# Performance work log

Hardware: AMD Instinct MI355X
Metric: run time of the kernel (lower is better)

The kernel has to match this reference:

```python
"""One inference step of a hybrid decoder trunk (1 layer) for a prompt group and a sample group
sharing the same weights.

Layer (pre-RMSNorm, plain residual adds):
  xn = RMSNorm(h)
  z  = xn @ w_in  (single combined projection; columns partitioned among head groups)
      [ q (8x128) | k (8x128) | v (8x128) | g (1024) | u (1024) | vg (1024) ]
  retention head group (8 heads): rotary q/k, multi-scale decay gamma_h = 1 - 2^(-5-h),
      chunkwise-recurrent form (chunk 128), per-head RMS group norm, swish(g) gate -> 1024 ch
  chunk spatial-gating head group (8 groups x 128 ch): u*(W_s[g] vn + b[g]) inside 128-aligned chunks,
      W_s masked lower-triangular (diagonal included), vn = LayerNorm(gelu(vg)) -> 1024 ch
  h = h + concat(ret, gmlp) @ w_o
  ConvFFN: a = RMSNorm(h) @ w_up (2*D_FF), causal depthwise conv width 3 over positions,
      split -> silu(gate) * up -> @ w_down ; h = h + ffn
  per-layer embedding: h = h + (p[i] @ w_ple_proj) * sigmoid(RMSNorm(h) @ w_ple_gate)
Final RMSNorm.

Inputs:
  x_prompt (BATCH, SEQ, D_MODEL), x_sample (DEC_BATCH, DEC_SEQ, D_MODEL)
  p_prompt (DEPTH, BATCH, SEQ, 256), p_sample (DEPTH, DEC_BATCH, DEC_SEQ, 256)
  state_ret  (DEPTH, DEC_BATCH, RET_HEADS, RET_DK, RET_DV)  retention recurrent matrix state
  state_conv (DEPTH, DEC_BATCH, CONV_W-1, 2*D_FF)          last 2 up-projected rows of the ConvFFN
  weights with leading DEPTH axis, g_final (D_MODEL,)
Outputs (tuple):
  y_prompt          (BATCH, SEQ, D_MODEL)
  y_sample          (DEC_BATCH, DEC_SEQ, D_MODEL)
  ret_state_prompt  (DEPTH, BATCH, RET_HEADS, RET_DK, RET_DV)
  conv_state_prompt (DEPTH, BATCH, CONV_W-1, 2*D_FF)
  ret_state_sample  (DEPTH, DEC_BATCH, RET_HEADS, RET_DK, RET_DV)
  conv_state_sample (DEPTH, DEC_BATCH, CONV_W-1, 2*D_FF)
  gm_v_sample       (DEPTH, DEC_BATCH, DEC_SEQ, GM_WIDTH)  normalised v rows of the new chunk
"""
import math
import jax, jax.numpy as jnp
from jax import lax

D_MODEL = 2048
BATCH = 4
SEQ = 2048
DEPTH = 1
DEC_BATCH = 128
DEC_SEQ = 1
PAST_LEN = 16384

RET_HEADS = 8
RET_DK = 128
RET_DV = 128
RET_QK = RET_HEADS * RET_DK
RET_WIDTH = RET_HEADS * RET_DV
RET_CHUNK = 128
GM_GROUPS = 8
GM_GROUP_DIM = 128
GM_WIDTH = GM_GROUPS * GM_GROUP_DIM
GM_CHUNK = 128
MIX_WIDTH = RET_WIDTH + GM_WIDTH
IN_COLS = 2 * RET_QK + 2 * RET_WIDTH + 2 * GM_WIDTH
D_FF = 5632
CONV_W = 3
PLE_DIM = 256
ROPE_THETA = 10000.0
EPS = 1e-6


_SPLITS = [RET_QK, 2 * RET_QK, 2 * RET_QK + RET_WIDTH, 2 * RET_QK + 2 * RET_WIDTH,
           2 * RET_QK + 2 * RET_WIDTH + GM_WIDTH]


def _rmsnorm(x, g):
    x32 = x.astype(jnp.float32)
    y = x32 * lax.rsqrt(jnp.mean(x32 * x32, axis=-1, keepdims=True) + EPS)
    return (y * g.astype(jnp.float32)).astype(x.dtype)


def _layernorm(x, g, b):
    x32 = x.astype(jnp.float32)
    mu = jnp.mean(x32, axis=-1, keepdims=True)
    xc = x32 - mu
    y = xc * lax.rsqrt(jnp.mean(xc * xc, axis=-1, keepdims=True) + EPS)
    return (y * g.astype(jnp.float32) + b.astype(jnp.float32)).astype(x.dtype)


def _rope(x, pos):
    dh = x.shape[-1]
    half = dh // 2
    inv = ROPE_THETA ** (-jnp.arange(0, dh, 2, dtype=jnp.float32) / dh)
    ang = pos.astype(jnp.float32)[:, None] * inv[None, :]
    cos = jnp.cos(ang)[None, :, None, :]
    sin = jnp.sin(ang)[None, :, None, :]
    x1, x2 = x[..., :half], x[..., half:]
    return jnp.concatenate([x1 * cos - x2 * sin, x2 * cos + x1 * sin], axis=-1)


def _ret_chunk_len(L):
    if L % RET_CHUNK == 0:
        return RET_CHUNK
    if L < RET_CHUNK:
        return L
    return math.gcd(L, RET_CHUNK)


def _retention(q, k, v, S0):
    """Chunkwise-recurrent retention, exactly equal to S_t = gamma S_{t-1} + k_t v_t^T, o_t = q_t S_t.
    q, k: (B, L, H, DK) f32; v: (B, L, H, DV) f32; S0: (B, H, DK, DV) f32."""
    B, L, H, _ = q.shape
    c = _ret_chunk_len(L)
    n = L // c
    log_g = jnp.log1p(-jnp.exp2(-5.0 - jnp.arange(H, dtype=jnp.float32)))
    idx = jnp.arange(c, dtype=jnp.float32)
    diff = idx[:, None] - idx[None, :]
    dmask = jnp.where(diff >= 0, jnp.exp(log_g[:, None, None] * jnp.maximum(diff, 0.0)), 0.0)
    q_dec = jnp.exp(log_g[:, None] * (idx + 1.0))[..., None]
    k_dec = jnp.exp(log_g[:, None] * (c - 1.0 - idx))[..., None]
    c_dec = jnp.exp(log_g * c)[:, None, None]

    def to_chunks(t):
        return t.reshape(B, n, c, H, t.shape[-1]).transpose(1, 0, 3, 2, 4)

    def step(S, xs):
        qc, kc, vc = xs
        sc = jnp.einsum('bhid,bhjd->bhij', qc, kc) * dmask
        o = (jnp.einsum('bhij,bhje->bhie', sc, vc)
             + jnp.einsum('bhid,bhde->bhie', qc * q_dec, S))
        S = S * c_dec + jnp.einsum('bhjd,bhje->bhde', kc * k_dec, vc)
        return S, o

    S, o = lax.scan(step, S0, (to_chunks(q), to_chunks(k), to_chunks(v)))
    o = o.transpose(1, 0, 3, 2, 4).reshape(B, L, H, -1)
    return o, S


def _chunk_spatial(vn, ws, bs):
    """Per-group causal position mixing inside 128-aligned chunks.
    vn: (B, L, GM_WIDTH); ws: (G, C, C); bs: (G, C). Position within chunk = t mod C."""
    B, L, C = vn.shape
    c = L if L <= GM_CHUNK else GM_CHUNK
    Lp = -(-L // c) * c
    if Lp != L:
        vn = jnp.pad(vn, ((0, 0), (0, Lp - L), (0, 0)))
    n = Lp // c
    vr = vn.reshape(B, n, c, GM_GROUPS, GM_GROUP_DIM)
    mask = jnp.tril(jnp.ones((c, c), dtype=bool))
    wm = jnp.where(mask[None], ws[:, :c, :c], 0.0).astype(vn.dtype)
    out = jnp.einsum('gts,bnsgd->bntgd', wm, vr) + bs[:, :c].T.astype(vn.dtype)[None, None, :, :, None]
    return out.reshape(B, Lp, C)[:, :L]


def _layer(h, p, pos, S0, conv_buf, g_attn, w_in, gm_ln_g, gm_ln_b, gm_ws, gm_bs, w_o,
           g_ffn, w_up, conv_w, conv_b, w_down, g_ple, w_ple_gate, w_ple_proj):
    B, L, _ = h.shape
    dt = h.dtype
    xn = _rmsnorm(h, g_attn)
    z = xn @ w_in
    q, k, v, g, u, vg = jnp.split(z, _SPLITS, axis=-1)
    q = _rope(q.reshape(B, L, RET_HEADS, RET_DK).astype(jnp.float32), pos)
    k = _rope(k.reshape(B, L, RET_HEADS, RET_DK).astype(jnp.float32), pos) * (RET_DK ** -0.5)
    v = v.reshape(B, L, RET_HEADS, RET_DV).astype(jnp.float32)
    o, S_new = _retention(q, k, v, S0.astype(jnp.float32))
    o = o * lax.rsqrt(jnp.mean(o * o, axis=-1, keepdims=True) + EPS)
    ret_out = o.reshape(B, L, RET_WIDTH).astype(dt) * jax.nn.silu(g)
    u = jax.nn.gelu(u)
    vn = _layernorm(jax.nn.gelu(vg), gm_ln_g, gm_ln_b)
    gm_out = u * _chunk_spatial(vn, gm_ws, gm_bs)
    h = h + jnp.concatenate([ret_out, gm_out], axis=-1) @ w_o
    a = _rmsnorm(h, g_ffn) @ w_up
    a_ext = jnp.concatenate([conv_buf.astype(dt), a], axis=1)
    ac = (a_ext[:, 0:L] * conv_w[0] + a_ext[:, 1:L + 1] * conv_w[1]
          + a_ext[:, 2:L + 2] * conv_w[2] + conv_b)
    gate, up = jnp.split(ac, 2, axis=-1)
    h = h + (jax.nn.silu(gate) * up) @ w_down
    conv_new = a_ext[:, -(CONV_W - 1):]
    h = h + (p.astype(dt) @ w_ple_proj) * jax.nn.sigmoid(_rmsnorm(h, g_ple) @ w_ple_gate)
    return h, S_new, conv_new, vn


def setup_inputs(seed: int = 0) -> dict:
    key = jax.random.key(seed)
    ks = jax.random.split(key, 24)
    f32 = jnp.float32
    nrm = lambda k, shp, s: jax.random.normal(k, shp, f32) * s
    return {
        "x_prompt": nrm(ks[0], (BATCH, SEQ, D_MODEL), 1.0),
        "x_sample": nrm(ks[1], (DEC_BATCH, DEC_SEQ, D_MODEL), 1.0),
        "p_prompt": nrm(ks[2], (DEPTH, BATCH, SEQ, PLE_DIM), 1.0),
        "p_sample": nrm(ks[3], (DEPTH, DEC_BATCH, DEC_SEQ, PLE_DIM), 1.0),
        "state_ret": nrm(ks[4], (DEPTH, DEC_BATCH, RET_HEADS, RET_DK, RET_DV), 0.3),
        "state_conv": nrm(ks[5], (DEPTH, DEC_BATCH, CONV_W - 1, 2 * D_FF), 1.0),
        "g_attn": 1.0 + nrm(ks[6], (DEPTH, D_MODEL), 0.02),
        "w_in": nrm(ks[7], (DEPTH, D_MODEL, IN_COLS), D_MODEL ** -0.5),
        "gm_ln_g": 1.0 + nrm(ks[8], (DEPTH, GM_WIDTH), 0.02),
        "gm_ln_b": nrm(ks[9], (DEPTH, GM_WIDTH), 0.02),
        "gm_ws": nrm(ks[10], (DEPTH, GM_GROUPS, GM_CHUNK, GM_CHUNK), GM_CHUNK ** -0.5),
        "gm_bs": 1.0 + nrm(ks[11], (DEPTH, GM_GROUPS, GM_CHUNK), 0.02),
        "w_o": nrm(ks[12], (DEPTH, MIX_WIDTH, D_MODEL), MIX_WIDTH ** -0.5),
        "g_ffn": 1.0 + nrm(ks[13], (DEPTH, D_MODEL), 0.02),
        "w_up": nrm(ks[14], (DEPTH, D_MODEL, 2 * D_FF), D_MODEL ** -0.5),
        "conv_w": nrm(ks[15], (DEPTH, CONV_W, 2 * D_FF), CONV_W ** -0.5),
        "conv_b": nrm(ks[16], (DEPTH, 2 * D_FF), 0.02),
        "w_down": nrm(ks[17], (DEPTH, D_FF, D_MODEL), D_FF ** -0.5),
        "g_ple": 1.0 + nrm(ks[18], (DEPTH, D_MODEL), 0.02),
        "w_ple_gate": nrm(ks[19], (DEPTH, D_MODEL, D_MODEL), D_MODEL ** -0.5),
        "w_ple_proj": nrm(ks[20], (DEPTH, PLE_DIM, D_MODEL), PLE_DIM ** -0.5),
        "g_final": 1.0 + nrm(ks[21], (D_MODEL,), 0.02),
    }


def reference(x_prompt, x_sample, p_prompt, p_sample, state_ret, state_conv,
              g_attn, w_in, gm_ln_g, gm_ln_b, gm_ws, gm_bs, w_o, g_ffn, w_up, conv_w, conv_b,
              w_down, g_ple, w_ple_gate, w_ple_proj, g_final):
    Bp, Lp, _ = x_prompt.shape
    Bs, Ls, _ = x_sample.shape
    pos_p = jnp.arange(Lp, dtype=jnp.int32)
    pos_s = PAST_LEN + jnp.arange(Ls, dtype=jnp.int32)
    hp, hs = x_prompt, x_sample
    ret_p, conv_p, ret_s, conv_s, gmv_s = [], [], [], [], []
    for i in range(DEPTH):
        w = (g_attn[i], w_in[i], gm_ln_g[i], gm_ln_b[i], gm_ws[i], gm_bs[i], w_o[i],
             g_ffn[i], w_up[i], conv_w[i], conv_b[i], w_down[i], g_ple[i], w_ple_gate[i], w_ple_proj[i])
        S0p = jnp.zeros((Bp, RET_HEADS, RET_DK, RET_DV), jnp.float32)
        cb0p = jnp.zeros((Bp, CONV_W - 1, 2 * D_FF), x_prompt.dtype)
        hp, Sp, cp, _ = _layer(hp, p_prompt[i], pos_p, S0p, cb0p, *w)
        hs, Ss, cs, vs = _layer(hs, p_sample[i], pos_s, state_ret[i], state_conv[i], *w)
        ret_p.append(Sp.astype(state_ret.dtype))
        conv_p.append(cp.astype(state_conv.dtype))
        ret_s.append(Ss.astype(state_ret.dtype))
        conv_s.append(cs.astype(state_conv.dtype))
        gmv_s.append(vs)
    y_prompt = _rmsnorm(hp, g_final)
    y_sample = _rmsnorm(hs, g_final)
    return (y_prompt, y_sample, jnp.stack(ret_p), jnp.stack(conv_p),
            jnp.stack(ret_s), jnp.stack(conv_s), jnp.stack(gmv_s))
```

## Files before the change

### kernel.hip

```cpp
#include <hip/hip_runtime.h>
#include <hip/hip_cooperative_groups.h>
#include <cstdio>
#include <cstdint>
#include <cmath>
namespace cg = cooperative_groups;

#ifndef MK_N_LAUNCHES
#define MK_N_LAUNCHES 1
#endif

namespace pg8 {
#define PG8_LAS __attribute__((address_space(3)))
typedef unsigned short bf16_t;
typedef short bf16x8 __attribute__((ext_vector_type(8)));
typedef float f32x4 __attribute__((ext_vector_type(4)));
typedef unsigned u32x4 __attribute__((ext_vector_type(4)));
constexpr int BM = 256, BK = 64, HALF = 128, HTB = HALF * BK * 2  , STAGE_BYTES = 8 * HTB, NXCD = 8, WGM = 8;

__host__ __device__ __forceinline__ int lds_byte(int r, int c) { const int st = (r >> 4) * 2 + (c >> 5), rr = r & 15, cc = c & 31, ob = rr * 64 + cc * 2; return st * 1024 + (ob ^ (((ob >> 9) & 1) << 5)); }
__host__ __device__ __forceinline__ void stage_rc(int b, int& R, int& C) { const int st = b / 1024, sb = b % 1024, swz = sb ^ (((sb >> 9) & 1) << 5); R = (st >> 1) * 16 + swz / 64; C = (st & 1) * 32 + (swz % 64) / 2; }
__host__ __device__ __forceinline__ int perm32(int rho) { const int n = rho >> 4, i = rho & 15; return 8 * (i >> 2) + 4 * n + (i & 3); }

struct Unit { int pm, pn; };
struct Gemm { const bf16_t* A; const bf16_t* Bt; int M, N, K; };
// ... 121 lines not shown
    if constexpr (!ALIGN_EPI) { if (wr == 0) PG8_BAR; }
    PG8_BAR;
    if constexpr (Epi::AFTER_DRAIN) { E.fused(acc, cur, wr, wc, fr, fq, lds, wid, lane); S.done(cur); }
#undef PG8_SA
#undef PG8_SB
#undef PG8_STAGE
#undef PG8_LDA
#undef PG8_LDB
#undef PG8_MMA
#undef PG8_WAIT_V
#undef PG8_WAIT_L
#undef PG8_BAR
#undef PG8_SCHED
}
}

#define GAS __attribute__((address_space(1)))
#define LAS __attribute__((address_space(3)))
typedef unsigned short bf16;
typedef unsigned v4u __attribute__((ext_vector_type(4)));
typedef unsigned v2u __attribute__((ext_vector_type(2)));
typedef float f32x4 __attribute__((ext_vector_type(4)));
typedef float f32x2 __attribute__((ext_vector_type(2)));
typedef short bf16x8 __attribute__((ext_vector_type(8)));
#define XB_TMO      128
#define XB_XCNT(j)  (256  + 64 * (j))
#define XB_XSUB(j)  (1280 + 64 * (j))
#define XB_XGEN(j)  (2304 + 64 * (j))
#define XB_TOP      3328
#define XB_TOPGEN   3392
#define XCD_BAR_WORDS 3456
#define XB_SPIN_CAP (1u << 18)

__device__ __forceinline__ unsigned xb_ld(unsigned* p)              { return __hip_atomic_load(p, __ATOMIC_RELAXED, __HIP_MEMORY_SCOPE_AGENT); }
__device__ __forceinline__ unsigned xb_add(unsigned* p, unsigned v) { return __hip_atomic_fetch_add(p, v, __ATOMIC_RELAXED, __HIP_MEMORY_SCOPE_AGENT); }
__device__ __forceinline__ unsigned xb_xcc_id() { return (unsigned)__builtin_amdgcn_s_getreg((3 << 11) | 20) & 0xFu; }
#define XB_SPIN(cond, bar) do { unsigned _sp = 0; while (cond) { __builtin_amdgcn_s_sleep(1); \
    if ((++_sp & 255u) == 0u) { if (xb_ld(&(bar)[XB_TMO])) break; if (_sp > XB_SPIN_CAP) { atomicAdd(&(bar)[XB_TMO], 1u); break; } } } } while (0)

struct XcdBarrier {
    unsigned* bar; unsigned x;
    volatile LAS unsigned* st;
};

__device__ __forceinline__ XcdBarrier xcd_barrier_post(unsigned* bar, volatile LAS unsigned* st) {
    XcdBarrier b; b.bar = bar; b.x = xb_xcc_id(); b.st = st;
    if (threadIdx.x == 0) (void)xb_add(&bar[XB_XCNT(b.x)], 1u);
    return b;
}
__device__ __forceinline__ void xcd_barrier_complete(unsigned* bar, unsigned x, unsigned& nloc, unsigned& nx) {
    const unsigned G = gridDim.x * gridDim.y * gridDim.z;
    unsigned sum, cnt, mine, sp = 0u;
    for (;;) {
        sum = 0u; cnt = 0u; mine = 0u;
#pragma unroll
        for (unsigned j = 0; j < 16; ++j) { const unsigned c = xb_ld(&bar[XB_XCNT(j)]); sum += c; cnt += (c > 0u) ? 1u : 0u; mine = (j == x) ? c : mine; }
        if (sum == G) break;
        __builtin_amdgcn_s_sleep(1);
        if ((++sp & 255u) == 0u) { if (xb_ld(&bar[XB_TMO])) break; if (sp > XB_SPIN_CAP) { atomicAdd(&bar[XB_TMO], 1u); break; } }
    }
    nloc = mine > 0u ? mine : 1u; nx = cnt > 0u ? cnt : 1u;
}

__device__ __forceinline__ void xcd_barrier(const XcdBarrier& b) {
    asm volatile("s_waitcnt vmcnt(0)" ::: "memory");
    __syncthreads();
    if (threadIdx.x == 0) {
        unsigned* bar = b.bar;
        __builtin_amdgcn_s_waitcnt(0);
        unsigned nloc = b.st[0], nx = b.st[1];
        if (nloc == 0u) { xcd_barrier_complete(bar, b.x, nloc, nx); b.st[0] = nloc; b.st[1] = nx; }
        const unsigned old = xb_add(&bar[XB_XSUB(b.x)], 1u);
        const unsigned gen = old / nloc;
        if (old + 1u == (gen + 1u) * nloc) {
            __builtin_amdgcn_fence(__ATOMIC_RELEASE, "agent");
            asm volatile("s_waitcnt vmcnt(0)" ::: "memory");
            const unsigned og = xb_add(&bar[XB_TOP], 1u);
            const unsigned tg = og / nx;
            if (og + 1u == (tg + 1u) * nx) xb_add(&bar[XB_TOPGEN], 1u);
            else XB_SPIN(xb_ld(&bar[XB_TOPGEN]) == tg, bar);
            __builtin_amdgcn_fence(__ATOMIC_ACQUIRE, "agent");
            xb_add(&bar[XB_XGEN(b.x)], 1u);
            asm volatile("s_waitcnt vmcnt(0)" ::: "memory");
        } else {
            XB_SPIN(xb_ld(&bar[XB_XGEN(b.x)]) == gen, bar);
            __builtin_amdgcn_fence(__ATOMIC_ACQUIRE, "agent");
            asm volatile("s_waitcnt vmcnt(0)" ::: "memory");
        }
    }
    __syncthreads();
}

constexpr int MP = 8192, MS = 128, MT = MP + MS, D = 2048, NIN = 6144, NUP = 11264, DFF = 5632, PLE = 256, SEQ = 2048, NH = 8;
constexpr float EPS = 1e-6f;
constexpr int NPHASE = 10;
constexpr size_t MiB = 1u << 20;
constexpr size_t WS_BAR = 0, BAR_BYTES = 16384;
constexpr size_t WS_SS1 = 64 * 1024, WS_SS2 = 128 * 1024, WS_SS3 = 192 * 1024, WS_STATS = 256 * 1024;
constexpr size_t WS_ROPE = 1 * MiB, WS_ROPES = 2 * MiB;
constexpr size_t WS_WIN = 4 * MiB, WS_WO = 28 * MiB, WS_WUP = 36 * MiB, WS_WDN = 80 * MiB, WS_WG = 102 * MiB, WS_WP = 110 * MiB;
constexpr size_t WS_AB = 112 * MiB, WS_PB = 145 * MiB, WS_MIX = 150 * MiB, WS_Z = 183 * MiB, WS_ACT = 183 * MiB, WS_KV = 281 * MiB, WS_PP = 281 * MiB;
constexpr size_t WS_RAW = 313 * MiB, WS_AS = 335 * MiB, WS_END = 346 * MiB;
static_assert(WS_AB + (size_t)MT * D * 2 <= WS_PB && WS_PB + (size_t)MT * PLE * 2 <= WS_MIX && WS_MIX + (size_t)MT * D * 2 <= WS_Z, "ws map 1");
static_assert(WS_Z + (size_t)MT * NIN * 2 <= WS_KV && WS_ACT + (size_t)MT * DFF * 2 <= WS_KV && WS_KV + (size_t)512 * 16384 * 4 <= WS_RAW, "ws map 2");
static_assert(WS_RAW + (size_t)128 * 4 * NUP * 4 <= WS_AS && WS_AS + (size_t)MS * NUP * 4 <= WS_END && WS_PP + (size_t)MT * D * 4 <= WS_END, "ws map 3");
constexpr size_t O_RETP = 17039360, O_CONVP = 17563648, O_RETS = 17653760, O_CONVS = 34430976, O_GMV = 37314560, O_END = 37445632;
constexpr int LDS_BYTES = 147456, MISC_OFF = LDS_BYTES - 256;
constexpr int LDP = 136;
constexpr int TILE_B = 128 * LDP * 2;

struct Params { const float* in[22]; float* out; unsigned char* ws; float log2g[8]; float invf[64]; int ph_lo, ph_hi, use_cg, pad; };

#define LDS_WAIT() asm volatile("s_waitcnt lgkmcnt(0)" ::: "memory")
__device__ __forceinline__ float lo16(unsigned u) { return __uint_as_float(u << 16); }
__device__ __forceinline__ float hi16(unsigned u) { return __uint_as_float(u & 0xffff0000u); }
__device__ __forceinline__ float bf2f(bf16 b) { return __uint_as_float((unsigned)b << 16); }
__device__ __forceinline__ unsigned pk2(float lo, float hi) { return pg8::cvt_pk_bf16(lo, hi); }
__device__ __forceinline__ bf16 f2bf(float f) { return (bf16)(pg8::cvt_pk_bf16(f, 0.f) & 0xffffu); }
__device__ __forceinline__ float sigmoid_(float x) { return __builtin_amdgcn_rcpf(1.0f + __builtin_amdgcn_exp2f(-1.44269504089f * x)); }
__device__ __forceinline__ float silu_(float x) { return x * sigmoid_(x); }
__device__ __forceinline__ float gelu_(float x) { return x * sigmoid_(1.5957691216f * (x + 0.044715f * x * x * x)); }
__device__ __forceinline__ float wave_sum(float v) {
#pragma unroll
    for (int o = 1; o < 64; o <<= 1) v += __shfl_xor(v, o);
    return v;
}
__device__ __forceinline__ void atomic_addf(float* p, float v) { (void)__hip_atomic_fetch_add(p, v, __ATOMIC_RELAXED, __HIP_MEMORY_SCOPE_AGENT); }
template <int CTRL> __device__ __forceinline__ float dppf(float x) { return __int_as_float(__builtin_amdgcn_update_dpp(0, __float_as_int(x), CTRL, 0xf, 0xf, false)); }

using pg8::Unit;
struct EpiZ {
    static constexpr bool PERM = true, AFTER_DRAIN = false;
    bf16* Z;
    __device__ __forceinline__ void operator()(const f32x4 (&acc)[2][2][4][2], const Unit& u, int wr, int wc, int fr, int fq) const {
        const int row0 = u.pm * 256 + wr * 64 + fr, col0 = u.pn * 256 + wc * 32 + 8 * fq;
        const int mode = u.pn < 12 ? 0 : (u.pn < 16 ? 1 : 2);
#pragma unroll
        for (int ai = 0; ai < 2; ++ai)
#pragma unroll
            for (int m = 0; m < 4; ++m) { bf16* rowp = Z + (size_t)(row0 + ai * 128 + m * 16) * NIN + col0;
#pragma unroll
                for (int bj = 0; bj < 2; ++bj) { f32x4 v0 = acc[ai][bj][m][0], v1 = acc[ai][bj][m][1];
                    if (mode == 1) {
#pragma unroll
                        for (int j = 0; j < 4; ++j) { v0[j] = silu_(v0[j]); v1[j] = silu_(v1[j]); } }
                    else if (mode == 2) {
#pragma unroll
                        for (int j = 0; j < 4; ++j) { v0[j] = gelu_(v0[j]); v1[j] = gelu_(v1[j]); } }
                    v4u w; w.x = pk2(v0[0], v0[1]); w.y = pk2(v0[2], v0[3]); w.z = pk2(v1[0], v1[1]); w.w = pk2(v1[2], v1[3]);
                    *(v4u*)(rowp + bj * 128) = w; } }
    }
};
template <bool BASE_BF16> struct EpiRes {
    static constexpr bool PERM = false, AFTER_DRAIN = false;
    const float* base; bf16* hb; float* ss;
    __device__ __forceinline__ void operator()(const f32x4 (&acc)[2][2][4][2], const Unit& u, int wr, int wc, int fr, int fq) const {
        const int row0 = u.pm * 256 + wr * 64 + fr, col0 = u.pn * 256 + wc * 32 + 4 * fq;
        float sacc[2][4];
#pragma unroll
        for (int ai = 0; ai < 2; ++ai) {
            f32x4 bs[4][2][2];
#pragma unroll
            for (int m = 0; m < 4; ++m)
#pragma unroll
                for (int bj = 0; bj < 2; ++bj)
#pragma unroll
                    for (int n = 0; n < 2; ++n) { const size_t o_ = (size_t)(row0 + ai * 128 + m * 16) * D + col0 + bj * 128 + n * 16;
                        if (BASE_BF16) { const v2u w = *(const v2u*)(hb + o_); bs[m][bj][n] = (f32x4){lo16(w.x), hi16(w.x), lo16(w.y), hi16(w.y)}; }
                        else bs[m][bj][n] = *(const f32x4*)(base + o_); }
#pragma unroll
            for (int m = 0; m < 4; ++m) { const size_t off = (size_t)(row0 + ai * 128 + m * 16) * D + col0; float s = 0.f;
#pragma unroll
                for (int bj = 0; bj < 2; ++bj)
#pragma unroll
                    for (int n = 0; n < 2; ++n) { const f32x4 o = bs[m][bj][n] + acc[ai][bj][m][n];
                        v2u w; w.x = pk2(o[0], o[1]); w.y = pk2(o[2], o[3]); *(v2u*)(hb + off + bj * 128 + n * 16) = w;
                        s += (o[0] * o[0] + o[1] * o[1]) + (o[2] * o[2] + o[3] * o[3]); }
                s += __shfl_xor(s, 16); s += __shfl_xor(s, 32); sacc[ai][m] = s; }
            asm volatile("" ::: "memory"); }
        if (fq == 0) {
#pragma unroll
            for (int ai = 0; ai < 2; ++ai)
#pragma unroll
                for (int m = 0; m < 4; ++m) atomic_addf(ss + row0 + ai * 128 + m * 16, sacc[ai][m]); }
    }
};
struct EpiPP {
    static constexpr bool PERM = false, AFTER_DRAIN = false;
    bf16* pp;
    __device__ __forceinline__ void operator()(const f32x4 (&acc)[2][2][4][2], const Unit& u, int wr, int wc, int fr, int fq) const {
        const int row0 = u.pm * 256 + wr * 64 + fr, col0 = u.pn * 256 + wc * 32 + 4 * fq;
#pragma unroll
        for (int ai = 0; ai < 2; ++ai)
#pragma unroll
            for (int m = 0; m < 4; ++m) { bf16* rowp = pp + (size_t)(row0 + ai * 128 + m * 16) * D + col0;
#pragma unroll
                for (int bj = 0; bj < 2; ++bj)
#pragma unroll
                    for (int n = 0; n < 2; ++n) { const f32x4 v = acc[ai][bj][m][n]; v2u w; w.x = pk2(v[0], v[1]); w.y = pk2(v[2], v[3]); *(v2u*)(rowp + bj * 128 + n * 16) = w; } }
    }
};
struct EpiGate {
    static constexpr bool PERM = false, AFTER_DRAIN = false;
    const bf16* pp; const bf16* hb; float* h; const float* ss2; float* ss3;
    __device__ __forceinline__ void operator()(const f32x4 (&acc)[2][2][4][2], const Unit& u, int wr, int wc, int fr, int fq) const {
        const int row0 = u.pm * 256 + wr * 64 + fr, col0 = u.pn * 256 + wc * 32 + 4 * fq;
        float sacc[2][4];
#pragma unroll
        for (int ai = 0; ai < 2; ++ai)
#pragma unroll
            for (int mp = 0; mp < 2; ++mp) {
                f32x4 hv[2][2][2]; v2u pw[2][2][2]; float r2[2];
#pragma unroll
                for (int mm = 0; mm < 2; ++mm) { const int row = row0 + ai * 128 + (2 * mp + mm) * 16; r2[mm] = ss2[row];
#pragma unroll
                    for (int bj = 0; bj < 2; ++bj)
#pragma unroll
                        for (int n = 0; n < 2; ++n) { { const v2u hw = *(const v2u*)(hb + (size_t)row * D + col0 + bj * 128 + n * 16); hv[mm][bj][n] = (f32x4){lo16(hw.x), hi16(hw.x), lo16(hw.y), hi16(hw.y)}; } pw[mm][bj][n] = *(const v2u*)(pp + (size_t)row * D + col0 + bj * 128 + n * 16); } }
#pragma unroll
                for (int mm = 0; mm < 2; ++mm) { const int m = 2 * mp + mm; const size_t off = (size_t)(row0 + ai * 128 + m * 16) * D + col0; float s = 0.f;
                    const float rr = __builtin_amdgcn_rsqf(r2[mm] * (1.0f / D) + EPS);
#pragma unroll
                    for (int bj = 0; bj < 2; ++bj)
#pragma unroll
                        for (int n = 0; n < 2; ++n) { const v2u p2 = pw[mm][bj][n]; const f32x4 pv = {lo16(p2.x), hi16(p2.x), lo16(p2.y), hi16(p2.y)}; const f32x4 a = acc[ai][bj][m][n]; f32x4 o;
#pragma unroll
                            for (int j = 0; j < 4; ++j) o[j] = hv[mm][bj][n][j] + pv[j] * sigmoid_(rr * a[j]);
                            *(f32x4*)(h + off + bj * 128 + n * 16) = o; s += (o[0] * o[0] + o[1] * o[1]) + (o[2] * o[2] + o[3] * o[3]); }
                    s += __shfl_xor(s, 16); s += __shfl_xor(s, 32); sacc[ai][m] = s; }
                asm volatile("" ::: "memory"); }
        if (fq == 0) {
#pragma unroll
            for (int ai = 0; ai < 2; ++ai)
#pragma unroll
                for (int m = 0; m < 4; ++m) atomic_addf(ss3 + row0 + ai * 128 + m * 16, sacc[ai][m]); }
    }
};
struct EpiUp {
    static constexpr bool PERM = false, AFTER_DRAIN = false;
    bf16* act; float* raw; const float* ss1; const float* cw; const float* cb;
    __device__ __forceinline__ void operator()(const f32x4 (&acc)[2][2][4][2], const Unit& u, int wr, int wc, int fr, int fq) const {
        const int row0 = u.pm * 256 + wr * 64 + fr;
        float rs[2][4];
#pragma unroll
        for (int ai = 0; ai < 2; ++ai)
#pragma unroll
            for (int m = 0; m < 4; ++m) rs[ai][m] = __builtin_amdgcn_rsqf(ss1[row0 + ai * 128 + m * 16] * (1.0f / D) + EPS);
#pragma unroll
        for (int n = 0; n < 2; ++n) {
            const int cg_ = u.pn * 128 + wc * 32 + 16 * n + 4 * fq;
            const f32x4 w0g = *(const f32x4*)(cw + cg_), w1g = *(const f32x4*)(cw + NUP + cg_), w2g = *(const f32x4*)(cw + 2 * NUP + cg_), bg = *(const f32x4*)(cb + cg_);
            const f32x4 w0u = *(const f32x4*)(cw + DFF + cg_), w1u = *(const f32x4*)(cw + NUP + DFF + cg_), w2u = *(const f32x4*)(cw + 2 * NUP + DFF + cg_), bu = *(const f32x4*)(cb + DFF + cg_);
#pragma unroll
            for (int ai = 0; ai < 2; ++ai) {
                f32x4 pg = {0.f, 0.f, 0.f, 0.f}, pu = {0.f, 0.f, 0.f, 0.f};
#pragma unroll
                for (int m = 0; m < 4; ++m) {
                    const int row = row0 + ai * 128 + m * 16;
                    const f32x4 g = acc[ai][0][m][n] * rs[ai][m], up = acc[ai][1][m][n] * rs[ai][m];
                    if (m == 0 && fr < 2) { float* rp = raw + ((size_t)(row >> 6) * 4 + 2 + fr) * NUP + cg_; *(f32x4*)rp = g; *(f32x4*)(rp + DFF) = up; }
                    if (m == 3 && fr >= 14) { float* rp = raw + ((size_t)(row >> 6) * 4 + (fr - 14)) * NUP + cg_; *(f32x4*)rp = g; *(f32x4*)(rp + DFF) = up; }
                    f32x4 o;
#pragma unroll
                    for (int j = 0; j < 4; ++j) {
                        const float g1 = dppf<0x121>(fr == 15 ? pg[j] : g[j]), g2 = dppf<0x122>(fr >= 14 ? pg[j] : g[j]);
                        const float u1 = dppf<0x121>(fr == 15 ? pu[j] : up[j]), u2 = dppf<0x122>(fr >= 14 ? pu[j] : up[j]);
                        const float ag = w0g[j] * g2 + w1g[j] * g1 + w2g[j] * g[j] + bg[j];
                        const float au = w0u[j] * u2 + w1u[j] * u1 + w2u[j] * up[j] + bu[j];
                        o[j] = silu_(ag) * au; }
                    v2u w; w.x = pk2(o[0], o[1]); w.y = pk2(o[2], o[3]);
                    *(v2u*)(act + (size_t)row * DFF + cg_) = w;
                    pg = g; pu = up; } } }
    }
};

template <int RT, class F>
__device__ __forceinline__ void skinny_gemm(LAS unsigned char* lds, const bf16* A, const bf16* Bt, int N, int K, int u0, int ustride, const F& f) {
    const int tid = threadIdx.x, lane = tid & 63, w = tid >> 6, fr = lane & 15, fq = lane >> 4;
    constexpr int nrb = 8 / RT, ROWS = 16 * RT;
    const int nunits = nrb * (N / 32), kw = K / 8;
    LAS float* red = (LAS float*)lds;
    for (int u = u0; u < nunits; u += ustride) {
        const int rb = u % nrb, cb = u / nrb, row0 = rb * ROWS, col0 = cb * 32;
        f32x4 acc[RT][2];
#pragma unroll
        for (int rt = 0; rt < RT; ++rt) { acc[rt][0] = (f32x4){0.f, 0.f, 0.f, 0.f}; acc[rt][1] = (f32x4){0.f, 0.f, 0.f, 0.f}; }
        const bf16* ap = A + (size_t)(row0 + fr) * K + w * kw + 8 * fq;
        const bf16* bp = Bt + (size_t)(col0 + fr) * K + w * kw + 8 * fq;
#pragma unroll (RT <= 2 ? 8 : 2)
        for (int k = 0; k < kw; k += 32) {
            const bf16x8 b0 = *(const bf16x8*)(bp + k), b1 = *(const bf16x8*)(bp + (size_t)16 * K + k);
#pragma unroll
            for (int rt = 0; rt < RT; ++rt) { const bf16x8 av = *(const bf16x8*)(ap + (size_t)rt * 16 * K + k);
                acc[rt][0] = __builtin_amdgcn_mfma_f32_16x16x32_bf16(b0, av, acc[rt][0], 0, 0, 0);
                acc[rt][1] = __builtin_amdgcn_mfma_f32_16x16x32_bf16(b1, av, acc[rt][1], 0, 0, 0); }
        }
#pragma unroll
        for (int rt = 0; rt < RT; ++rt)
#pragma unroll
            for (int ct = 0; ct < 2; ++ct) *(LAS f32x4*)(red + (w * ROWS + 16 * rt + fr) * 32 + 16 * ct + 4 * fq) = acc[rt][ct];
        __syncthreads();
#pragma unroll
        for (int it = 0; it < RT; ++it) { const int e = tid + 512 * it, r = e >> 5, c = e & 31; float v = 0.f;
#pragma unroll
            for (int ww = 0; ww < 8; ++ww) v += red[(ww * ROWS + r) * 32 + c];
            f(row0 + r, col0 + c, v); }
        __syncthreads();
    }
}
__device__ __forceinline__ float half_wave_sum(float v) {
#pragma unroll
    for (int o = 1; o < 32; o <<= 1) v += __shfl_xor(v, o);
    return v;
}

__device__ __forceinline__ void transpose_item(const float* W, int K, int N, const float* g, bf16* WT, bool upmap, LAS float* scr, int item, int lane) {
    const int nblk = N / 64, kb = item / nblk, nb = item % nblk, k0 = 64 * kb, n0 = 64 * nb;
    const float* src = W + (size_t)k0 * N + n0 + lane;
#pragma unroll
    for (int h = 0; h < 2; ++h) {
        float v[32];
#pragma unroll
        for (int i = 0; i < 32; ++i) v[i] = src[(size_t)(32 * h + i) * N];
#pragma unroll
        for (int i = 0; i < 32; ++i) { float x = v[i]; if (g) x *= g[k0 + 32 * h + i]; scr[(32 * h + i) * 65 + lane] = x; }
    }
    LDS_WAIT(); asm volatile("" ::: "memory");
    const int c = lane & 7;
#pragma unroll
    for (int j = 0; j < 8; ++j) { const int n = (lane >> 3) + 8 * j; const LAS float* s = scr + (8 * c) * 65 + n;
        v4u o; o.x = pk2(s[0 * 65], s[1 * 65]); o.y = pk2(s[2 * 65], s[3 * 65]); o.z = pk2(s[4 * 65], s[5 * 65]); o.w = pk2(s[6 * 65], s[7 * 65]);
        int R = n0 + n; if (upmap) { const int half = R >= DFF ? 1 : 0, jj = R - half * DFF; R = 256 * (jj >> 7) + 128 * half + (jj & 127); }
        *(v4u*)(WT + (size_t)R * K + k0 + 8 * c) = o; }
    LDS_WAIT(); asm volatile("" ::: "memory");
}
__device__ __forceinline__ void rms_row_to_bf16(const float* xrow, bf16* orow, int lane) {
    const f32x4* xr = (const f32x4*)xrow + lane;
    f32x4 v[8]; float s = 0.f;
#pragma unroll
    for (int j = 0; j < 8; ++j) { v[j] = xr[64 * j]; s += (v[j][0] * v[j][0] + v[j][1] * v[j][1]) + (v[j][2] * v[j][2] + v[j][3] * v[j][3]); }
    const float r = __builtin_amdgcn_rsqf(wave_sum(s) * (1.0f / D) + EPS);
    v2u* o8 = (v2u*)orow + lane;
#pragma unroll
    for (int j = 0; j < 8; ++j) { v2u w; w.x = pk2(v[j][0] * r, v[j][1] * r); w.y = pk2(v[j][2] * r, v[j][3] * r); o8[64 * j] = w; }
}

__device__ __forceinline__ void mm128(f32x4 (&acc)[8], const LAS bf16* A, const LAS bf16* B, int wave, int fr, int fq) {
#pragma unroll
    for (int ks = 0; ks < 4; ++ks) {
        const bf16x8 a = *(const LAS bf16x8*)(A + (16 * wave + fr) * LDP + 32 * ks + 8 * fq);
#pragma unroll
        for (int ct = 0; ct < 8; ++ct) { const bf16x8 b = *(const LAS bf16x8*)(B + (16 * ct + fr) * LDP + 32 * ks + 8 * fq);
            acc[ct] = __builtin_amdgcn_mfma_f32_16x16x32_bf16(b, a, acc[ct], 0, 0, 0); }
    }
}
template <bool TRANS, bool DEC>
__device__ __forceinline__ void stage_rope(LAS bf16* dst, const bf16* zb, const float* rope, float scale, float l2g, int tid) {
#pragma unroll
    for (int it = 0; it < 2; ++it) { const int idx = tid + 512 * it, j = idx >> 3, d8 = idx & 7;
        const v4u x1 = *(const v4u*)(zb + (size_t)j * NIN + 8 * d8), x2 = *(const v4u*)(zb + (size_t)j * NIN + 64 + 8 * d8);
        const f32x4* rp = (const f32x4*)(rope + (size_t)(j * 64 + 8 * d8) * 2);
        float sc = scale; if (DEC) sc *= __builtin_amdgcn_exp2f(l2g * (float)(127 - j));
        float o1[8], o2[8];
#pragma unroll
        for (int p = 0; p < 4; ++p) { const f32x4 cs = rp[p]; const float a0 = lo16(x1[p]), a1 = hi16(x1[p]), b0 = lo16(x2[p]), b1 = hi16(x2[p]);
            o1[2 * p] = (a0 * cs[0] - b0 * cs[1]) * sc; o2[2 * p] = (b0 * cs[0] + a0 * cs[1]) * sc;
            o1[2 * p + 1] = (a1 * cs[2] - b1 * cs[3]) * sc; o2[2 * p + 1] = (b1 * cs[2] + a1 * cs[3]) * sc; }
        if (!TRANS) { v4u w1, w2;
#pragma unroll
            for (int p = 0; p < 4; ++p) { w1[p] = pk2(o1[2 * p], o1[2 * p + 1]); w2[p] = pk2(o2[2 * p], o2[2 * p + 1]); }
            *(LAS v4u*)(dst + j * LDP + 8 * d8) = w1; *(LAS v4u*)(dst + j * LDP + 64 + 8 * d8) = w2; }
        else {
#pragma unroll
            for (int i = 0; i < 8; ++i) { dst[(8 * d8 + i) * LDP + j] = f2bf(o1[i]); dst[(64 + 8 * d8 + i) * LDP + j] = f2bf(o2[i]); } }
    }
}
__device__ __forceinline__ void stage_T(LAS bf16* dst, const bf16* zb, int tid) {
#pragma unroll
    for (int it = 0; it < 4; ++it) { const int idx = tid + 512 * it, j = idx >> 4, c8 = idx & 15;
        const v4u x = *(const v4u*)(zb + (size_t)j * NIN + 8 * c8);
#pragma unroll
        for (int p = 0; p < 4; ++p) { dst[(8 * c8 + 2 * p) * LDP + j] = (bf16)(x[p] & 0xffffu); dst[(8 * c8 + 2 * p + 1) * LDP + j] = (bf16)(x[p] >> 16); } }
}


struct RopeX { v4u x1[2], x2[2]; };
struct RopeCS { f32x4 cs[2][4]; };
struct TileX { v4u x[4]; };
__device__ __forceinline__ void rope_load(RopeX& r, const bf16* zb, int tid) {
#pragma unroll
    for (int it = 0; it < 2; ++it) { const int idx = tid + 512 * it, j = idx >> 3, d8 = idx & 7; r.x1[it] = *(const v4u*)(zb + (size_t)j * NIN + 8 * d8); r.x2[it] = *(const v4u*)(zb + (size_t)j * NIN + 64 + 8 * d8); }
}
__device__ __forceinline__ void rope_cs_load(RopeCS& c, const float* rope, int tid) {
#pragma unroll
    for (int it = 0; it < 2; ++it) { const int idx = tid + 512 * it, j = idx >> 3, d8 = idx & 7; const f32x4* rp = (const f32x4*)(rope + (size_t)(j * 64 + 8 * d8) * 2);
#pragma unroll
        for (int p = 0; p < 4; ++p) c.cs[it][p] = rp[p]; }
}
template <bool TRANS, bool DEC>
__device__ __forceinline__ void rope_commit(LAS bf16* dst, const RopeX& r, const RopeCS& c, float scale, float l2g, int tid) {
#pragma unroll
    for (int it = 0; it < 2; ++it) { const int idx = tid + 512 * it, j = idx >> 3, d8 = idx & 7;
        float sc = scale; if (DEC) sc *= __builtin_amdgcn_exp2f(l2g * (float)(127 - j));
        float o1[8], o2[8];
#pragma unroll
        for (int p = 0; p < 4; ++p) { const f32x4 cs = c.cs[it][p]; const float a0 = lo16(r.x1[it][p]), a1 = hi16(r.x1[it][p]), b0 = lo16(r.x2[it][p]), b1 = hi16(r.x2[it][p]);
            o1[2 * p] = (a0 * cs[0] - b0 * cs[1]) * sc; o2[2 * p] = (b0 * cs[0] + a0 * cs[1]) * sc;
            o1[2 * p + 1] = (a1 * cs[2] - b1 * cs[3]) * sc; o2[2 * p + 1] = (b1 * cs[2] + a1 * cs[3]) * sc; }
        if (!TRANS) { v4u w1, w2;
#pragma unroll
            for (int p = 0; p < 4; ++p) { w1[p] = pk2(o1[2 * p], o1[2 * p + 1]); w2[p] = pk2(o2[2 * p], o2[2 * p + 1]); }
            *(LAS v4u*)(dst + j * LDP + 8 * d8) = w1; *(LAS v4u*)(dst + j * LDP + 64 + 8 * d8) = w2; }
        else {
#pragma unroll
            for (int i = 0; i < 8; ++i) { dst[(8 * d8 + i) * LDP + j] = f2bf(o1[i]); dst[(64 + 8 * d8 + i) * LDP + j] = f2bf(o2[i]); } }
    }
}
__device__ __forceinline__ void tile_load(TileX& t, const bf16* zb, int tid) {
#pragma unroll
    for (int it = 0; it < 4; ++it) { const int idx = tid + 512 * it, j = idx >> 4, c8 = idx & 15; t.x[it] = *(const v4u*)(zb + (size_t)j * NIN + 8 * c8); }
}
__device__ __forceinline__ void tile_commit_T(LAS bf16* dst, const TileX& t, int tid) {
#pragma unroll
    for (int it = 0; it < 4; ++it) { const int idx = tid + 512 * it, j = idx >> 4, c8 = idx & 15;
#pragma unroll
        for (int p = 0; p < 4; ++p) { dst[(8 * c8 + 2 * p) * LDP + j] = (bf16)(t.x[it][p] & 0xffffu); dst[(8 * c8 + 2 * p + 1) * LDP + j] = (bf16)(t.x[it][p] >> 16); } }
}

__global__ void __launch_bounds__(512, 2) mk_fwd(Params a) {
    extern __shared__ __attribute__((aligned(16))) unsigned char lds_raw[];
    LAS unsigned char* lds = (LAS unsigned char*)lds_raw;
    const int tid = threadIdx.x, lane = tid & 63, wave = __builtin_amdgcn_readfirstlane(tid >> 6), fr = lane & 15, fq = lane >> 4;
    const int G = gridDim.x, blk = blockIdx.x;
    const int gw = blk * 8 + wave, NGW = G * 8;
    const int gt = blk * 512 + tid, NGT = G * 512;
    unsigned char* ws = a.ws;
    const float* x_p = a.in[0]; const float* x_s = a.in[1]; const float* p_p = a.in[2]; const float* p_s = a.in[3];
    const float* state_ret = a.in[4]; const float* state_conv = a.in[5];
    const float* gm_ln_g = a.in[8]; const float* gm_ln_b = a.in[9]; const float* gm_ws = a.in[10]; const float* gm_bs = a.in[11];
    const float* conv_w = a.in[15]; const float* conv_b = a.in[16]; const float* g_final = a.in[21];
    float* out = a.out;
    float* SS1 = (float*)(ws + WS_SS1); float* SS2 = (float*)(ws + WS_SS2); float* SS3 = (float*)(ws + WS_SS3); float* STATS = (float*)(ws + WS_STATS);
    float* ROPE = (float*)(ws + WS_ROPE); float* ROPES = (float*)(ws + WS_ROPES);
    bf16* Win_t = (bf16*)(ws + WS_WIN); bf16* Wo_t = (bf16*)(ws + WS_WO); bf16* Wup_t = (bf16*)(ws + WS_WUP); bf16* Wdn_t = (bf16*)(ws + WS_WDN); bf16* Wg_t = (bf16*)(ws + WS_WG); bf16* Wp_t = (bf16*)(ws + WS_WP);
    bf16* AB = (bf16*)(ws + WS_AB); bf16* PB = (bf16*)(ws + WS_PB); bf16* MIX = (bf16*)(ws + WS_MIX); bf16* Z = (bf16*)(ws + WS_Z); bf16* ACT = (bf16*)(ws + WS_ACT);
    float* KV = (float*)(ws + WS_KV); bf16* PP = (bf16*)(ws + WS_PP); float* RAW = (float*)(ws + WS_RAW); float* AS = (float*)(ws + WS_AS);

    volatile LAS unsigned* MISC = (volatile LAS unsigned*)(lds + MISC_OFF);
    if (tid < 64) MISC[tid] = 0u;
    __syncthreads();
    XcdBarrier bar; bar.bar = (unsigned*)(ws + WS_BAR); bar.x = 0; bar.st = nullptr;
    if (MK_N_LAUNCHES == 1) bar = xcd_barrier_post((unsigned*)(ws + WS_BAR), MISC + 8);
    const int lo = a.ph_lo, hi = a.ph_hi;
#ifndef PHMASK
#define PHMASK 0xffff
#endif
#define IN(k) (((PHMASK >> (k)) & 1) && lo <= (k) && (k) < hi)
#define SEAM(k) do { if (IN(k) && IN((k) + 1)) { if (a.use_cg) cg::this_grid().sync(); else xcd_barrier(bar); } } while (0)

    if (IN(0)) {
        LAS float* scr = (LAS float*)(lds + wave * 16640);
        constexpr int I_IN = (D / 64) * (NIN / 64), I_O = (D / 64) * (D / 64), I_UP = (D / 64) * (NUP / 64), I_DN = (DFF / 64) * (D / 64), I_G = I_O, I_P = (PLE / 64) * (D / 64);
        constexpr int NITEMS = I_IN + I_O + I_UP + I_DN + I_G + I_P;
        for (int it = gw; it < NITEMS; it += NGW) {
            int r = it;
            if (r < I_UP) { transpose_item(a.in[14], D, NUP, a.in[13], Wup_t, true, scr, r, lane); continue; } r -= I_UP;
            if (r < I_IN) { transpose_item(a.in[7], D, NIN, a.in[6], Win_t, false, scr, r, lane); continue; } r -= I_IN;
            if (r < I_DN) { transpose_item(a.in[17], DFF, D, nullptr, Wdn_t, false, scr, r, lane); continue; } r -= I_DN;
            if (r < I_O) { transpose_item(a.in[12], D, D, nullptr, Wo_t, false, scr, r, lane); continue; } r -= I_O;
            if (r < I_G) { transpose_item(a.in[19], D, D, a.in[18], Wg_t, false, scr, r, lane); continue; } r -= I_G;
            transpose_item(a.in[20], PLE, D, nullptr, Wp_t, false, scr, r, lane);
        }
        for (int m = gw; m < MT; m += NGW) rms_row_to_bf16(m < MP ? x_p + (size_t)m * D : x_s + (size_t)(m - MP) * D, AB + (size_t)m * D, lane);
        for (int i = gt; i < MT * PLE / 4; i += NGT) { const f32x4 v = i < MP * PLE / 4 ? ((const f32x4*)p_p)[i] : ((const f32x4*)p_s)[i - MP * PLE / 4]; v2u w; w.x = pk2(v[0], v[1]); w.y = pk2(v[2], v[3]); ((v2u*)PB)[i] = w; }
        for (int i = gt; i < SEQ * 64 + 64; i += NGT) { const int pos = i < SEQ * 64 ? (i >> 6) : 16384, fi = i & 63;
            const float ang = (float)pos * a.invf[fi]; double t = (double)ang * 0.15915494309189535; t -= __builtin_rint(t); const float rev = (float)t;
// ... 310 lines not shown
```

Measured before the change: 1.212 ms.

## Widen epilogue accesses via permuted layout, batch skinny GEMM loads, nontemporal weight reads

Switches the residual, per-layer-projection and gate epilogues to the permuted accumulator layout (PERM=true). Each lane then owns 8 contiguous columns, so the epilogues use 16-byte loads and stores in place of 8-byte ones. The skinny GEMM for small RT now issues all A/B loads for 8 k-steps before the MFMAs, giving more memory-level parallelism at the cost of more registers. Weight-transpose reads become nontemporal loads to reduce cache pollution. Correctness depends on the PERM path in the main GEMM matching the new column mapping.

Result: faster. 1.184 ms (-2.3%).

```diff
diff --git a/kernel.hip b/kernel.hip
--- a/kernel.hip
+++ b/kernel.hip
@@ -297,10 +297,10 @@
     }
 };
 template <bool BASE_BF16> struct EpiRes {
-    static constexpr bool PERM = false, AFTER_DRAIN = false;
+    static constexpr bool PERM = true, AFTER_DRAIN = false;
     const float* base; bf16* hb; float* ss;
     __device__ __forceinline__ void operator()(const f32x4 (&acc)[2][2][4][2], const Unit& u, int wr, int wc, int fr, int fq) const {
-        const int row0 = u.pm * 256 + wr * 64 + fr, col0 = u.pn * 256 + wc * 32 + 4 * fq;
+        const int row0 = u.pm * 256 + wr * 64 + fr, col0 = u.pn * 256 + wc * 32 + 8 * fq;
         float sacc[2][4];
 #pragma unroll
         for (int ai = 0; ai < 2; ++ai) {
@@ -308,19 +308,15 @@
 #pragma unroll
             for (int m = 0; m < 4; ++m)
 #pragma unroll
-                for (int bj = 0; bj < 2; ++bj)
-#pragma unroll
-                    for (int n = 0; n < 2; ++n) { const size_t o_ = (size_t)(row0 + ai * 128 + m * 16) * D + col0 + bj * 128 + n * 16;
-                        if (BASE_BF16) { const v2u w = *(const v2u*)(hb + o_); bs[m][bj][n] = (f32x4){lo16(w.x), hi16(w.x), lo16(w.y), hi16(w.y)}; }
-                        else bs[m][bj][n] = *(const f32x4*)(base + o_); }
+                for (int bj = 0; bj < 2; ++bj) { const size_t o_ = (size_t)(row0 + ai * 128 + m * 16) * D + col0 + bj * 128;
+                    if (BASE_BF16) { const v4u w = *(const v4u*)(hb + o_); bs[m][bj][0] = (f32x4){lo16(w.x), hi16(w.x), lo16(w.y), hi16(w.y)}; bs[m][bj][1] = (f32x4){lo16(w.z), hi16(w.z), lo16(w.w), hi16(w.w)}; }
+                    else { bs[m][bj][0] = *(const f32x4*)(base + o_); bs[m][bj][1] = *(const f32x4*)(base + o_ + 4); } }
 #pragma unroll
             for (int m = 0; m < 4; ++m) { const size_t off = (size_t)(row0 + ai * 128 + m * 16) * D + col0; float s = 0.f;
 #pragma unroll
-                for (int bj = 0; bj < 2; ++bj)
-#pragma unroll
-                    for (int n = 0; n < 2; ++n) { const f32x4 o = bs[m][bj][n] + acc[ai][bj][m][n];
-                        v2u w; w.x = pk2(o[0], o[1]); w.y = pk2(o[2], o[3]); *(v2u*)(hb + off + bj * 128 + n * 16) = w;
-                        s += (o[0] * o[0] + o[1] * o[1]) + (o[2] * o[2] + o[3] * o[3]); }
+                for (int bj = 0; bj < 2; ++bj) { const f32x4 o0 = bs[m][bj][0] + acc[ai][bj][m][0], o1 = bs[m][bj][1] + acc[ai][bj][m][1];
+                    v4u w; w.x = pk2(o0[0], o0[1]); w.y = pk2(o0[2], o0[3]); w.z = pk2(o1[0], o1[1]); w.w = pk2(o1[2], o1[3]); *(v4u*)(hb + off + bj * 128) = w;
+                    s += ((o0[0] * o0[0] + o0[1] * o0[1]) + (o0[2] * o0[2] + o0[3] * o0[3])) + ((o1[0] * o1[0] + o1[1] * o1[1]) + (o1[2] * o1[2] + o1[3] * o1[3])); }
                 s += __shfl_xor(s, 16); s += __shfl_xor(s, 32); sacc[ai][m] = s; }
             asm volatile("" ::: "memory"); }
         if (fq == 0) {
@@ -331,49 +327,45 @@
     }
 };
 struct EpiPP {
-    static constexpr bool PERM = false, AFTER_DRAIN = false;
+    static constexpr bool PERM = true, AFTER_DRAIN = false;
     bf16* pp;
     __device__ __forceinline__ void operator()(const f32x4 (&acc)[2][2][4][2], const Unit& u, int wr, int wc, int fr, int fq) const {
-        const int row0 = u.pm * 256 + wr * 64 + fr, col0 = u.pn * 256 + wc * 32 + 4 * fq;
+        const int row0 = u.pm * 256 + wr * 64 + fr, col0 = u.pn * 256 + wc * 32 + 8 * fq;
 #pragma unroll
         for (int ai = 0; ai < 2; ++ai)
 #pragma unroll
             for (int m = 0; m < 4; ++m) { bf16* rowp = pp + (size_t)(row0 + ai * 128 + m * 16) * D + col0;
 #pragma unroll
-                for (int bj = 0; bj < 2; ++bj)
-#pragma unroll
-                    for (int n = 0; n < 2; ++n) { const f32x4 v = acc[ai][bj][m][n]; v2u w; w.x = pk2(v[0], v[1]); w.y = pk2(v[2], v[3]); *(v2u*)(rowp + bj * 128 + n * 16) = w; } }
+                for (int bj = 0; bj < 2; ++bj) { const f32x4 v0 = acc[ai][bj][m][0], v1 = acc[ai][bj][m][1]; v4u w; w.x = pk2(v0[0], v0[1]); w.y = pk2(v0[2], v0[3]); w.z = pk2(v1[0], v1[1]); w.w = pk2(v1[2], v1[3]); *(v4u*)(rowp + bj * 128) = w; } }
     }
 };
 struct EpiGate {
-    static constexpr bool PERM = false, AFTER_DRAIN = false;
+    static constexpr bool PERM = true, AFTER_DRAIN = false;
     const bf16* pp; const bf16* hb; float* h; const float* ss2; float* ss3;
     __device__ __forceinline__ void operator()(const f32x4 (&acc)[2][2][4][2], const Unit& u, int wr, int wc, int fr, int fq) const {
-        const int row0 = u.pm * 256 + wr * 64 + fr, col0 = u.pn * 256 + wc * 32 + 4 * fq;
+        const int row0 = u.pm * 256 + wr * 64 + fr, col0 = u.pn * 256 + wc * 32 + 8 * fq;
         float sacc[2][4];
 #pragma unroll
-        for (int ai = 0; ai < 2; ++ai)
-#pragma unroll
-            for (int mp = 0; mp < 2; ++mp) {
-                f32x4 hv[2][2][2]; v2u pw[2][2][2]; float r2[2];
-#pragma unroll
-                for (int mm = 0; mm < 2; ++mm) { const int row = row0 + ai * 128 + (2 * mp + mm) * 16; r2[mm] = ss2[row];
-#pragma unroll
-                    for (int bj = 0; bj < 2; ++bj)
-#pragma unroll
-                        for (int n = 0; n < 2; ++n) { { const v2u hw = *(const v2u*)(hb + (size_t)row * D + col0 + bj * 128 + n * 16); hv[mm][bj][n] = (f32x4){lo16(hw.x), hi16(hw.x), lo16(hw.y), hi16(hw.y)}; } pw[mm][bj][n] = *(const v2u*)(pp + (size_t)row * D + col0 + bj * 128 + n * 16); } }
-#pragma unroll
-                for (int mm = 0; mm < 2; ++mm) { const int m = 2 * mp + mm; const size_t off = (size_t)(row0 + ai * 128 + m * 16) * D + col0; float s = 0.f;
-                    const float rr = __builtin_amdgcn_rsqf(r2[mm] * (1.0f / D) + EPS);
-#pragma unroll
-                    for (int bj = 0; bj < 2; ++bj)
-#pragma unroll
-                        for (int n = 0; n < 2; ++n) { const v2u p2 = pw[mm][bj][n]; const f32x4 pv = {lo16(p2.x), hi16(p2.x), lo16(p2.y), hi16(p2.y)}; const f32x4 a = acc[ai][bj][m][n]; f32x4 o;
-#pragma unroll
-                            for (int j = 0; j < 4; ++j) o[j] = hv[mm][bj][n][j] + pv[j] * sigmoid_(rr * a[j]);
-                            *(f32x4*)(h + off + bj * 128 + n * 16) = o; s += (o[0] * o[0] + o[1] * o[1]) + (o[2] * o[2] + o[3] * o[3]); }
-                    s += __shfl_xor(s, 16); s += __shfl_xor(s, 32); sacc[ai][m] = s; }
-                asm volatile("" ::: "memory"); }
+        for (int ai = 0; ai < 2; ++ai) {
+            v4u hw[4][2], pw[4][2]; float r2[4];
+#pragma unroll
+            for (int m = 0; m < 4; ++m) { const int row = row0 + ai * 128 + m * 16; r2[m] = ss2[row];
+#pragma unroll
+                for (int bj = 0; bj < 2; ++bj) { hw[m][bj] = *(const v4u*)(hb + (size_t)row * D + col0 + bj * 128); pw[m][bj] = *(const v4u*)(pp + (size_t)row * D + col0 + bj * 128); } }
+#pragma unroll
+            for (int m = 0; m < 4; ++m) { const size_t off = (size_t)(row0 + ai * 128 + m * 16) * D + col0; float s = 0.f;
+                const float rr = __builtin_amdgcn_rsqf(r2[m] * (1.0f / D) + EPS);
+#pragma unroll
+                for (int bj = 0; bj < 2; ++bj) { const v4u h4 = hw[m][bj], p4 = pw[m][bj];
+                    const f32x4 hv0 = {lo16(h4.x), hi16(h4.x), lo16(h4.y), hi16(h4.y)}, hv1 = {lo16(h4.z), hi16(h4.z), lo16(h4.w), hi16(h4.w)};
+                    const f32x4 pv0 = {lo16(p4.x), hi16(p4.x), lo16(p4.y), hi16(p4.y)}, pv1 = {lo16(p4.z), hi16(p4.z), lo16(p4.w), hi16(p4.w)};
+                    const f32x4 a0 = acc[ai][bj][m][0], a1 = acc[ai][bj][m][1]; f32x4 o0, o1;
+#pragma unroll
+                    for (int j = 0; j < 4; ++j) { o0[j] = hv0[j] + pv0[j] * sigmoid_(rr * a0[j]); o1[j] = hv1[j] + pv1[j] * sigmoid_(rr * a1[j]); }
+                    *(f32x4*)(h + off + bj * 128) = o0; *(f32x4*)(h + off + bj * 128 + 4) = o1;
+                    s += ((o0[0] * o0[0] + o0[1] * o0[1]) + (o0[2] * o0[2] + o0[3] * o0[3])) + ((o1[0] * o1[0] + o1[1] * o1[1]) + (o1[2] * o1[2] + o1[3] * o1[3])); }
+                s += __shfl_xor(s, 16); s += __shfl_xor(s, 32); sacc[ai][m] = s; }
+            asm volatile("" ::: "memory"); }
         if (fq == 0) {
 #pragma unroll
             for (int ai = 0; ai < 2; ++ai)
@@ -432,7 +424,23 @@
         for (int rt = 0; rt < RT; ++rt) { acc[rt][0] = (f32x4){0.f, 0.f, 0.f, 0.f}; acc[rt][1] = (f32x4){0.f, 0.f, 0.f, 0.f}; }
         const bf16* ap = A + (size_t)(row0 + fr) * K + w * kw + 8 * fq;
         const bf16* bp = Bt + (size_t)(col0 + fr) * K + w * kw + 8 * fq;
-#pragma unroll (RT <= 2 ? 8 : 2)
+        if constexpr (RT <= 2) {
+            int k = 0;
+            for (; k + 256 <= kw; k += 256) { bf16x8 bq[8][2], aq[8][RT];
+#pragma unroll
+                for (int kk = 0; kk < 8; ++kk) { bq[kk][0] = *(const bf16x8*)(bp + k + 32 * kk); bq[kk][1] = *(const bf16x8*)(bp + (size_t)16 * K + k + 32 * kk);
+#pragma unroll
+                    for (int rt = 0; rt < RT; ++rt) aq[kk][rt] = *(const bf16x8*)(ap + (size_t)rt * 16 * K + k + 32 * kk); }
+#pragma unroll
+                for (int kk = 0; kk < 8; ++kk)
+#pragma unroll
+                    for (int rt = 0; rt < RT; ++rt) { acc[rt][0] = __builtin_amdgcn_mfma_f32_16x16x32_bf16(bq[kk][0], aq[kk][rt], acc[rt][0], 0, 0, 0); acc[rt][1] = __builtin_amdgcn_mfma_f32_16x16x32_bf16(bq[kk][1], aq[kk][rt], acc[rt][1], 0, 0, 0); } }
+            for (; k < kw; k += 32) { const bf16x8 b0 = *(const bf16x8*)(bp + k), b1 = *(const bf16x8*)(bp + (size_t)16 * K + k);
+#pragma unroll
+                for (int rt = 0; rt < RT; ++rt) { const bf16x8 av = *(const bf16x8*)(ap + (size_t)rt * 16 * K + k);
+                    acc[rt][0] = __builtin_amdgcn_mfma_f32_16x16x32_bf16(b0, av, acc[rt][0], 0, 0, 0); acc[rt][1] = __builtin_amdgcn_mfma_f32_16x16x32_bf16(b1, av, acc[rt][1], 0, 0, 0); } }
+        } else {
+#pragma unroll 2
         for (int k = 0; k < kw; k += 32) {
             const bf16x8 b0 = *(const bf16x8*)(bp + k), b1 = *(const bf16x8*)(bp + (size_t)16 * K + k);
 #pragma unroll
@@ -440,6 +448,7 @@
                 acc[rt][0] = __builtin_amdgcn_mfma_f32_16x16x32_bf16(b0, av, acc[rt][0], 0, 0, 0);
                 acc[rt][1] = __builtin_amdgcn_mfma_f32_16x16x32_bf16(b1, av, acc[rt][1], 0, 0, 0); }
         }
+        }
 #pragma unroll
         for (int rt = 0; rt < RT; ++rt)
 #pragma unroll
@@ -466,7 +475,7 @@
     for (int h = 0; h < 2; ++h) {
         float v[32];
 #pragma unroll
-        for (int i = 0; i < 32; ++i) v[i] = src[(size_t)(32 * h + i) * N];
+        for (int i = 0; i < 32; ++i) v[i] = __builtin_nontemporal_load(src + (size_t)(32 * h + i) * N);
 #pragma unroll
         for (int i = 0; i < 32; ++i) { float x = v[i]; if (g) x *= g[k0 + 32 * h + i]; scr[(32 * h + i) * 65 + lane] = x; }
     }
```
